# Optimization experiments

Measured on AMD Instinct MI355X. Metric: run time of the kernel, lower is better.

The kernel has to match this reference:

```python
import jax
import jax.numpy as jnp
from jax import lax

D_MODEL = 2048
BATCH = 4
SEQ = 2048
DEPTH = 1

GRID_W = 64
CTX_LEN = 256
HGRN_HEADS = 8
HGRN_HEAD_DIM = 128
HGRN_WIDTH = HGRN_HEADS * HGRN_HEAD_DIM
HGRN_CHUNK = 64
NA_HEADS = 8
NA_HEAD_DIM = 128
NA_WIDTH = NA_HEADS * NA_HEAD_DIM
WIN_R = 8
WIN_C = 16
ROPE_THETA = 10000.0
FFN_HIDDEN = 5632
CONV_W = 3
N_MOD = 6
EPS = 1e-6
IN_COLS = 5 * HGRN_WIDTH + 3 * NA_WIDTH + 2 * D_MODEL


def rmsnorm(x, g):
    xf = x.astype(jnp.float32)
    y = xf * lax.rsqrt(jnp.mean(xf * xf, axis=-1, keepdims=True) + EPS)
    return (y * g.astype(jnp.float32)).astype(x.dtype)


def modulate(h, shift, scale):
    return h * (1.0 + scale) + shift


def split_heads(t, n_heads):
    return t.reshape(t.shape[:-1] + (n_heads, t.shape[-1] // n_heads))


def split_columns(p):
    sizes = (HGRN_WIDTH,) * 5 + (NA_WIDTH,) * 3 + (D_MODEL, D_MODEL)
    outs, off = [], 0
    for s in sizes:
        outs.append(p[..., off:off + s])
        off += s
    return outs


def hgrn2_chunk_scan(q, logf, k, v, s0):
    bsz, L, nh, d = q.shape
    nc = L // HGRN_CHUNK

    def to_chunks(t):
        return t.reshape(bsz, nc, HGRN_CHUNK, nh, d).transpose(1, 0, 3, 2, 4)

    causal = jnp.tril(jnp.ones((HGRN_CHUNK, HGRN_CHUNK), dtype=bool))[:, :, None]

    def step(S, inp):
        qc, gc, kc, vc = inp
        cum = jnp.cumsum(gc, axis=2)
        o_inter = jnp.einsum('bhtk,bhkv->bhtv', qc * jnp.exp(cum), S)
        diff = cum[:, :, :, None, :] - cum[:, :, None, :, :]
        decay = jnp.where(causal, jnp.exp(jnp.where(causal, diff, 0.0)), 0.0)
        scores = jnp.einsum('bhtk,bhsk,bhtsk->bhts', qc, kc, decay)
        o_intra = jnp.einsum('bhts,bhsv->bhtv', scores, vc)
        last = cum[:, :, -1:, :]
        S_new = jnp.exp(last[:, :, 0, :])[..., None] * S + jnp.einsum('bhsk,bhsv->bhkv', kc * jnp.exp(last - cum), vc)
        return S_new, o_inter + o_intra

    s_fin, o = lax.scan(step, s0, (to_chunks(q), to_chunks(logf), to_chunks(k), to_chunks(v)))
    return o.transpose(1, 0, 3, 2, 4).reshape(bsz, L, nh, d), s_fin


def hgrn2_prep(q, f_logit, i_val, lb):
    f = lb + (1.0 - lb) * jax.nn.sigmoid(f_logit.astype(jnp.float32))
    return (split_heads(q.astype(jnp.float32), HGRN_HEADS),
            split_heads(jnp.log(f), HGRN_HEADS),
            split_heads(1.0 - f, HGRN_HEADS),
            split_heads(i_val.astype(jnp.float32), HGRN_HEADS))


def hgrn2_direction(ctx_in, lat_in, lb, reverse):
    ctx_t = hgrn2_prep(ctx_in[0], ctx_in[1], ctx_in[2], lb)
    lat_t = hgrn2_prep(lat_in[0], lat_in[1], lat_in[2], lb)
    if reverse:
        ctx_t = tuple(jnp.flip(t, axis=1) for t in ctx_t)
        lat_t = tuple(jnp.flip(t, axis=1) for t in lat_t)
    bsz = lat_t[0].shape[0]
    s0 = jnp.zeros((bsz, HGRN_HEADS, HGRN_HEAD_DIM, HGRN_HEAD_DIM), jnp.float32)
    o_ctx, s_ctx = hgrn2_chunk_scan(ctx_t[0], ctx_t[1], ctx_t[2], ctx_t[3], s0)
    o_lat, _ = hgrn2_chunk_scan(lat_t[0], lat_t[1], lat_t[2], lat_t[3], s_ctx)
    if reverse:
        o_ctx = jnp.flip(o_ctx, axis=1)
        o_lat = jnp.flip(o_lat, axis=1)
    return o_lat, o_ctx


def hgrn2_readout(o, g, norm_g, dtype):
    on = o * lax.rsqrt(jnp.mean(o * o, axis=-1, keepdims=True) + EPS) * norm_g.astype(jnp.float32)
    y = on.reshape(o.shape[:2] + (HGRN_WIDTH,)) * jax.nn.silu(g.astype(jnp.float32))
    return y.astype(dtype)


def qk_norm(t, g):
    tf = t.astype(jnp.float32)
    return tf * lax.rsqrt(jnp.mean(tf * tf, axis=-1, keepdims=True) + EPS) * g.astype(jnp.float32)


def axial_rope(t):
    L, d = t.shape[1], t.shape[-1]
    pos = jnp.arange(L, dtype=jnp.int32)
    row = (pos // GRID_W).astype(jnp.float32)
    col = (pos % GRID_W).astype(jnp.float32)
    half = d // 2
    nf = half // 2
    inv = ROPE_THETA ** (-jnp.arange(nf, dtype=jnp.float32) / nf)

    def rot(u, p):
        ang = p[:, None] * inv[None, :]
        cos = jnp.cos(ang)[None, :, None, :]
        sin = jnp.sin(ang)[None, :, None, :]
        u1, u2 = u[..., :nf], u[..., nf:]
        return jnp.concatenate([u1 * cos - u2 * sin, u1 * sin + u2 * cos], axis=-1)

    return jnp.concatenate([rot(t[..., :half], row), rot(t[..., half:], col)], axis=-1)


def neighbourhood_attention(q, k, v, k_ctx, v_ctx, rel_bias):
    bsz, L, nh, d = q.shape
    rows = L // GRID_W
    kr = min(WIN_R, rows)
    scale = d ** -0.5
    r = jnp.arange(rows)
    w = jnp.arange(GRID_W)
    row_start = jnp.clip(r - WIN_R // 2, 0, rows - kr)
    row_idx = row_start[:, None] + jnp.arange(kr)[None, :]
    col_start = jnp.clip(w - WIN_C // 2, 0, GRID_W - WIN_C)
    col_in = (w[None, :] >= col_start[:, None]) & (w[None, :] < col_start[:, None] + WIN_C)
    qg = q.reshape(bsz, rows, GRID_W, nh, d)
    kg = k.reshape(bsz, rows, GRID_W, nh, d)[:, row_idx]
    vg = v.reshape(bsz, rows, GRID_W, nh, d)[:, row_idx]
    s_band = jnp.einsum('brchd,brjwhd->bhrcjw', qg, kg).astype(jnp.float32) * scale
    dr = row_idx - r[:, None]
    dc = jnp.clip(w[None, :] - w[:, None], -(WIN_C - 1), WIN_C - 1)
    bias = rel_bias[:, (dr + WIN_R - 1)[:, None, :, None], (dc + WIN_C - 1)[None, :, None, :]]
    s_band = jnp.where(col_in[:, None, :], s_band + bias.astype(jnp.float32)[None], -jnp.inf)
    s_ctx = jnp.einsum('brchd,bnhd->bhrcn', qg, k_ctx).astype(jnp.float32) * scale
    n_band = kr * GRID_W
    s = jnp.concatenate([s_band.reshape(bsz, nh, rows, GRID_W, n_band), s_ctx], axis=-1)
    p = jax.nn.softmax(s, axis=-1)
    p_band = p[..., :n_band].reshape(bsz, nh, rows, GRID_W, kr, GRID_W)
    p_ctx = p[..., n_band:]
    o = jnp.einsum('bhrcjw,brjwhd->brchd', p_band, vg) + jnp.einsum('bhrcn,bnhd->brchd', p_ctx, v_ctx)
    return o.reshape(bsz, L, nh * d)


def context_attention(q, k, v):
    bsz, n, nh, d = q.shape
    s = jnp.einsum('bnhd,bmhd->bhnm', q, k).astype(jnp.float32) * (d ** -0.5)
    p = jax.nn.softmax(s, axis=-1)
    return jnp.einsum('bhnm,bmhd->bnhd', p, v).reshape(bsz, n, nh * d)


def branch_merge(y_a, y_b, gate_a, gate_b, w_a, w_b, w_o):
    z = jax.nn.sigmoid(gate_a) * (y_a @ w_a) + jax.nn.sigmoid(gate_b) * (y_b @ w_b)
    return z @ w_o


def dwconv_centred(u, w, b):
    L = u.shape[1]
    up = jnp.pad(u, ((0, 0), (1, 1), (0, 0)))
    return up[:, 0:L] * w[0] + up[:, 1:L + 1] * w[1] + up[:, 2:L + 2] * w[2] + b


def conv_ffn(h, w1, w3, cw, cb, w2):
    u = dwconv_centred(h @ w1, cw, cb)
    return (jax.nn.silu(u) * (h @ w3)) @ w2


def setup_inputs(seed: int = 0) -> dict:
    key = jax.random.key(seed)
    ks = jax.random.split(key, 24)

    def nrm(k, shape, scale):
        return jax.random.normal(k, shape, jnp.float32) * scale

    return {
        'x': nrm(ks[0], (BATCH, SEQ, D_MODEL), 1.0),
        'c': nrm(ks[1], (BATCH, D_MODEL), 1.0),
        'ctx': nrm(ks[2], (BATCH, CTX_LEN, D_MODEL), 1.0),
        'c_ctx': nrm(ks[3], (D_MODEL,), 1.0),
        'ada_w': nrm(ks[4], (DEPTH, D_MODEL, N_MOD * D_MODEL), D_MODEL ** -0.5),
        'ada_b': nrm(ks[5], (DEPTH, N_MOD * D_MODEL), 0.01),
        'norm1_g': 1.0 + nrm(ks[6], (DEPTH, D_MODEL), 0.02),
        'norm2_g': 1.0 + nrm(ks[7], (DEPTH, D_MODEL), 0.02),
        'w_in': nrm(ks[8], (DEPTH, D_MODEL, IN_COLS), D_MODEL ** -0.5),
        'hgrn_lb_logits': nrm(ks[9], (2, DEPTH + 1, HGRN_WIDTH), 0.5),
        'hgrn_norm_g': 1.0 + nrm(ks[10], (DEPTH, HGRN_HEAD_DIM), 0.02),
        'na_q_norm_g': 1.0 + nrm(ks[11], (DEPTH, NA_HEAD_DIM), 0.02),
        'na_k_norm_g': 1.0 + nrm(ks[12], (DEPTH, NA_HEAD_DIM), 0.02),
        'na_rel_bias': nrm(ks[13], (DEPTH, NA_HEADS, 2 * WIN_R - 1, 2 * WIN_C - 1), 0.1),
        'w_branch_a': nrm(ks[14], (DEPTH, HGRN_WIDTH, D_MODEL), HGRN_WIDTH ** -0.5),
        'w_branch_b': nrm(ks[15], (DEPTH, NA_WIDTH, D_MODEL), NA_WIDTH ** -0.5),
        'w_out': nrm(ks[16], (DEPTH, D_MODEL, D_MODEL), D_MODEL ** -0.5),
        'ffn_w1': nrm(ks[17], (DEPTH, D_MODEL, FFN_HIDDEN), D_MODEL ** -0.5),
        'ffn_w3': nrm(ks[18], (DEPTH, D_MODEL, FFN_HIDDEN), D_MODEL ** -0.5),
        'ffn_conv_w': nrm(ks[19], (DEPTH, CONV_W, FFN_HIDDEN), CONV_W ** -0.5),
        'ffn_conv_b': nrm(ks[20], (DEPTH, FFN_HIDDEN), 0.01),
        'ffn_w2': nrm(ks[21], (DEPTH, FFN_HIDDEN, D_MODEL), FFN_HIDDEN ** -0.5),
    }


def reference(x, c, ctx, c_ctx, ada_w, ada_b, norm1_g, norm2_g, w_in, hgrn_lb_logits, hgrn_norm_g,
              na_q_norm_g, na_k_norm_g, na_rel_bias, w_branch_a, w_branch_b, w_out,
              ffn_w1, ffn_w3, ffn_conv_w, ffn_conv_b, ffn_w2):
    lower_bounds = jnp.cumsum(jax.nn.softmax(hgrn_lb_logits.astype(jnp.float32), axis=1), axis=1)
    xc = ctx
    for l in range(DEPTH):
        last_layer = l == DEPTH - 1
        mod_l = jax.nn.silu(c) @ ada_w[l] + ada_b[l]
        mod_c = jax.nn.silu(c_ctx) @ ada_w[l] + ada_b[l]
        sh1, sc1, g1, sh2, sc2, g2 = [m[:, None, :] for m in jnp.split(mod_l, N_MOD, axis=-1)]
        sh1c, sc1c, g1c, sh2c, sc2c, g2c = jnp.split(mod_c, N_MOD, axis=-1)

        h = modulate(rmsnorm(x, norm1_g[l]), sh1, sc1)
        hc = modulate(rmsnorm(xc, norm1_g[l]), sh1c, sc1c)
        qa, fwa, fba, ia, ga, qn, kn, vn, gta, gtb = split_columns(h @ w_in[l])
        qa_c, fwa_c, fba_c, ia_c, ga_c, qn_c, kn_c, vn_c, gta_c, gtb_c = split_columns(hc @ w_in[l])

        o_lf, o_cf = hgrn2_direction((qa_c, fwa_c, ia_c), (qa, fwa, ia), lower_bounds[0, l], False)
        o_lb, o_cb = hgrn2_direction((qa_c, fba_c, ia_c), (qa, fba, ia), lower_bounds[1, l], True)
        y_a = hgrn2_readout(o_lf + o_lb, ga, hgrn_norm_g[l], x.dtype)

        q_n = axial_rope(qk_norm(split_heads(qn, NA_HEADS), na_q_norm_g[l]))
        k_n = axial_rope(qk_norm(split_heads(kn, NA_HEADS), na_k_norm_g[l]))
        v_n = split_heads(vn, NA_HEADS)
        k_c = qk_norm(split_heads(kn_c, NA_HEADS), na_k_norm_g[l])
        v_c = split_heads(vn_c, NA_HEADS)
        y_b = neighbourhood_attention(q_n, k_n, v_n, k_c, v_c, na_rel_bias[l]).astype(x.dtype)

        x_mid = x + g1 * branch_merge(y_a, y_b, gta, gtb, w_branch_a[l], w_branch_b[l], w_out[l])

        h2 = modulate(rmsnorm(x_mid, norm2_g[l]), sh2, sc2)
        x_new = x_mid + g2 * conv_ffn(h2, ffn_w1[l], ffn_w3[l], ffn_conv_w[l], ffn_conv_b[l], ffn_w2[l])

        if not last_layer:
            y_a_c = hgrn2_readout(o_cf + o_cb, ga_c, hgrn_norm_g[l], x.dtype)
            q_c = qk_norm(split_heads(qn_c, NA_HEADS), na_q_norm_g[l])
# ... rest of the reference not shown
```

## Files before the change

kernel.hip:

```cpp
#include <hip/hip_runtime.h>
#include <cstdio>
#include <cstdint>
#include <cmath>

__device__ __forceinline__ int lane_id() { int l; asm volatile("v_mbcnt_lo_u32_b32 %0, -1, 0\n\tv_mbcnt_hi_u32_b32 %0, -1, %0" : "=v"(l)); return l; }
__device__ __forceinline__ int tid_of(int wave_id) { int t = wave_id * 64 + lane_id(); asm volatile("" : "+v"(t)); return t; }
namespace pg8 {
#define PG8_LAS __attribute__((address_space(3)))
typedef unsigned short bf16_t;
typedef short bf16x8 __attribute__((ext_vector_type(8)));
typedef float f32x4 __attribute__((ext_vector_type(4)));
typedef unsigned u32x4 __attribute__((ext_vector_type(4)));
constexpr int BM = 256, BK = 64, HALF = 128, HTB = HALF * BK * 2  , STAGE_BYTES = 8 * HTB, NXCD = 8, WGM = 8;

__host__ __device__ __forceinline__ int lds_byte(int r, int c) { const int st = (r >> 4) * 2 + (c >> 5), rr = r & 15, cc = c & 31, ob = rr * 64 + cc * 2; return st * 1024 + (ob ^ (((ob >> 9) & 1) << 5)); }
__host__ __device__ __forceinline__ void stage_rc(int b, int& R, int& C) { const int st = b / 1024, sb = b % 1024, swz = sb ^ (((sb >> 9) & 1) << 5); R = (st >> 1) * 16 + swz / 64; C = (st & 1) * 32 + (swz % 64) / 2; }
__host__ __device__ __forceinline__ int perm32(int rho) { const int n = rho >> 4, i = rho & 15; return 8 * (i >> 2) + 4 * n + (i & 3); }

struct Unit { int pm, pn; };
struct Gemm { const bf16_t* A; const bf16_t* Bt; int M, N, K; };

struct StaticOrder {
    int nM, nN, nwg, G, c;
    __host__ __device__ void init(int M, int N, int G_, int c_) { nM = M / BM; nN = N / BM; nwg = nM * nN; G = G_; c = c_; }
    __host__ __device__ bool next(int i, Unit& u) const {
        const long L = (long)i * G + c; if (L >= nwg) return false;
        int wgid = (int)L; { const int q = nwg / NXCD, r = nwg % NXCD, xcd = wgid % NXCD, off = wgid / NXCD; wgid = (xcd < r ? xcd * (q + 1) : r * (q + 1) + (xcd - r) * q) + off; }
        const int nig = WGM * nN, gid = wgid / nig, fm = gid * WGM, gsz = (nM - fm) < WGM ? (nM - fm) : WGM;
        u.pm = fm + ((wgid % nig) % gsz); u.pn = (wgid % nig) / gsz; return true;
    }
    __device__ __forceinline__ void a_ready(const Unit&) const {}
    __device__ __forceinline__ void done(const Unit&) const {}
};

template <class Epi, class Sched, bool ALIGN_EPI = false, bool SP2 = false>
__device__ __forceinline__ void gemm_phase(PG8_LAS unsigned char* lds, const Gemm g, const Sched& S, const Epi& E, const int wave_id_in) {
    int tid_o = tid_of(wave_id_in);
    const int tid = tid_o, wid = __builtin_amdgcn_readfirstlane(tid >> 6), lane = tid & 63, wr = wid >> 2, wc = wid & 3, fr = lane & 15, fq = lane >> 4;
    const int K = g.K, nt = K / BK;
    unsigned voffA[2], voffB[2];
#pragma unroll
    for (int i = 0; i < 2; ++i) { int R, C; stage_rc(tid * 16 + i * 8192, R, C); const int Rb = Epi::PERM ? ((R & ~31) + perm32(R & 31)) : R;
        voffA[i] = (unsigned)(R * K + C) * 2u; voffB[i] = (unsigned)(Rb * K + C) * 2u; }
    const size_t kstep = (size_t)(BK * 2);
    const size_t hstep = (size_t)HALF * K * 2;
    const size_t tstep = 2 * hstep;
    const unsigned ldsw = (unsigned)wid * 1024u;
    const int aoff = lds_byte(wr * 64 + fr, fq * 8), boff = lds_byte(wc * 32 + fr, fq * 8);
#define PG8_SA(b, h) (((b) * 2 + (h)) * HTB)
#define PG8_SB(b, h) ((4 + (b) * 2 + (h)) * HTB)
#define PG8_STAGE(bufoff, gbase, voff) do { _Pragma("unroll") for (int _i = 0; _i < 2; ++_i) \
        __builtin_amdgcn_global_load_lds((const unsigned*)((const char*)(gbase) + (voff)[_i]), (PG8_LAS unsigned*)(lds + (bufoff) + ldsw + _i * 8192), 16, 0, 0); } while (0)
#define PG8_LDA(dst, b, h) do { _Pragma("unroll") for (int m = 0; m < 4; ++m) _Pragma("unroll") for (int k = 0; k < 2; ++k) dst[m][k] = *(const PG8_LAS bf16x8*)(lds + PG8_SA(b, h) + aoff + m * 2048 + k * 1024); } while (0)
#define PG8_LDB(dst, b, h) do { _Pragma("unroll") for (int n = 0; n < 2; ++n) _Pragma("unroll") for (int k = 0; k < 2; ++k) dst[n][k] = *(const PG8_LAS bf16x8*)(lds + PG8_SB(b, h) + boff + n * 2048 + k * 1024); } while (0)
#define PG8_MMA(ai, bj, At, Bt) do { __builtin_amdgcn_s_setprio(1); _Pragma("unroll") for (int m = 0; m < 4; ++m) _Pragma("unroll") for (int n = 0; n < 2; ++n) _Pragma("unroll") for (int k = 0; k < 2; ++k) \
        acc[ai][bj][m][n] = __builtin_amdgcn_mfma_f32_16x16x32_bf16(Bt[n][k], At[m][k], acc[ai][bj][m][n], 0, 0, 0); __builtin_amdgcn_s_setprio(0); } while (0)
#define PG8_WAIT_V(n) asm volatile("s_waitcnt vmcnt(" #n ")" ::: "memory")
#define PG8_WAIT_L(n) asm volatile("s_waitcnt lgkmcnt(" #n ")" ::: "memory")
#define PG8_BAR __builtin_amdgcn_s_barrier()
#define PG8_SCHED __builtin_amdgcn_sched_barrier(0)
    Unit cur, nxt; int ui = 0;
    if (!S.next(0, cur)) return;
    f32x4 acc[2][2][4][2];
#pragma unroll
    for (int a = 0; a < 2; ++a)
#pragma unroll
        for (int b = 0; b < 2; ++b)
#pragma unroll
            for (int m = 0; m < 4; ++m)
#pragma unroll
                for (int n = 0; n < 2; ++n) acc[a][b][m][n] = (f32x4){0.f, 0.f, 0.f, 0.f};
    bf16x8 At[4][2], B0[2][2], B1[2][2];
    const char* cA = (const char*)g.A + (size_t)cur.pm * tstep; const char* cB = (const char*)g.Bt + (size_t)cur.pn * tstep;
    S.a_ready(cur);
    if constexpr (SP2) {
        PG8_STAGE(PG8_SB(0, 0), cB, voffB); PG8_STAGE(PG8_SB(0, 1), cB + hstep, voffB); PG8_STAGE(PG8_SA(0, 0), cA, voffA); PG8_STAGE(PG8_SA(0, 1), cA + hstep, voffA);
        if (wr == 1) PG8_BAR;
        PG8_WAIT_V(2); PG8_BAR;
        PG8_STAGE(PG8_SB(1, 0), cB + kstep, voffB); PG8_STAGE(PG8_SA(1, 0), cA + kstep, voffA); PG8_STAGE(PG8_SB(1, 1), cB + hstep + kstep, voffB);
        PG8_WAIT_V(6); PG8_BAR;
    } else {
        PG8_STAGE(PG8_SB(0, 0), cB, voffB); PG8_STAGE(PG8_SA(0, 0), cA, voffA); PG8_STAGE(PG8_SB(0, 1), cB + hstep, voffB); PG8_STAGE(PG8_SA(0, 1), cA + hstep, voffA);
        if (wr == 1) PG8_BAR;
        PG8_WAIT_V(4); PG8_BAR;
        PG8_STAGE(PG8_SB(1, 0), cB + kstep, voffB); PG8_STAGE(PG8_SA(1, 0), cA + kstep, voffA); PG8_STAGE(PG8_SB(1, 1), cB + hstep + kstep, voffB);
        PG8_WAIT_V(6); PG8_BAR;
    }
    for (;;) {
        const bool has_next = S.next(ui + 1, nxt);
        const char* nA = has_next ? (const char*)g.A + (size_t)nxt.pm * tstep : cA; const char* nB = has_next ? (const char*)g.Bt + (size_t)nxt.pn * tstep : cB;
        for (int t = 0; t < nt; t += 2) {
            const bool last = (t == nt - 2);
            const char* a1 = cA + (size_t)(t + 1) * kstep;
            const char* a2 = last ? nA : cA + (size_t)(t + 2) * kstep; const char* b2 = last ? nB : cB + (size_t)(t + 2) * kstep;
            const char* a3 = a2 + kstep; const char* b3 = b2 + kstep;
            if (last && has_next) S.a_ready(nxt);
            if constexpr (SP2) {
            PG8_LDB(B0, 0, 0); PG8_LDB(B1, 0, 1); PG8_SCHED; PG8_LDA(At, 0, 0); PG8_STAGE(PG8_SA(1, 1), a1 + hstep, voffA);
            PG8_WAIT_V(8); PG8_WAIT_L(0); PG8_BAR; PG8_MMA(0, 0, At, B0); PG8_MMA(0, 1, At, B1); PG8_BAR; PG8_SCHED;
            PG8_LDA(At, 0, 1); PG8_STAGE(PG8_SB(0, 0), b2, voffB); PG8_STAGE(PG8_SB(0, 1), b2 + hstep, voffB); PG8_STAGE(PG8_SA(0, 0), a2, voffA);
            PG8_WAIT_V(8); PG8_WAIT_L(0); PG8_BAR; PG8_MMA(1, 0, At, B0); PG8_MMA(1, 1, At, B1); PG8_BAR; PG8_SCHED;
            PG8_LDB(B0, 1, 0); PG8_LDB(B1, 1, 1); PG8_SCHED; PG8_LDA(At, 1, 0); PG8_STAGE(PG8_SA(0, 1), a2 + hstep, voffA);
            PG8_WAIT_V(8); PG8_WAIT_L(0); PG8_BAR; PG8_MMA(0, 0, At, B0); PG8_MMA(0, 1, At, B1); PG8_BAR; PG8_SCHED;
            PG8_LDA(At, 1, 1); PG8_STAGE(PG8_SB(1, 0), b3, voffB); PG8_STAGE(PG8_SB(1, 1), b3 + hstep, voffB); PG8_STAGE(PG8_SA(1, 0), a3, voffA);
            PG8_WAIT_V(8); PG8_WAIT_L(0); PG8_BAR; PG8_MMA(1, 0, At, B0); PG8_MMA(1, 1, At, B1); PG8_BAR; PG8_SCHED;
            } else {
            PG8_LDB(B0, 0, 0); PG8_SCHED; PG8_LDA(At, 0, 0); PG8_STAGE(PG8_SA(1, 1), a1 + hstep, voffA);
            PG8_WAIT_L(8); PG8_BAR; PG8_WAIT_L(0); PG8_MMA(0, 0, At, B0); PG8_BAR; PG8_SCHED;
            PG8_LDB(B1, 0, 1); PG8_STAGE(PG8_SB(0, 0), b2, voffB);
            PG8_BAR; PG8_WAIT_L(0); PG8_MMA(0, 1, At, B1); PG8_BAR;
            PG8_LDA(At, 0, 1); PG8_STAGE(PG8_SA(0, 0), a2, voffA);
            PG8_BAR; PG8_WAIT_L(0); PG8_MMA(1, 0, At, B0); PG8_BAR; PG8_SCHED;
            PG8_STAGE(PG8_SB(0, 1), b2 + hstep, voffB);
            PG8_WAIT_V(6); PG8_BAR; PG8_MMA(1, 1, At, B1); PG8_BAR;
            PG8_LDB(B0, 1, 0); PG8_SCHED; PG8_LDA(At, 1, 0); PG8_STAGE(PG8_SA(0, 1), a2 + hstep, voffA);
            PG8_WAIT_L(8); PG8_BAR; PG8_WAIT_L(0); PG8_MMA(0, 0, At, B0); PG8_BAR; PG8_SCHED;
            PG8_LDB(B1, 1, 1); PG8_STAGE(PG8_SB(1, 0), b3, voffB);
            PG8_BAR; PG8_WAIT_L(0); PG8_MMA(0, 1, At, B1); PG8_BAR;
            PG8_LDA(At, 1, 1); PG8_STAGE(PG8_SA(1, 0), a3, voffA);
            PG8_BAR; PG8_WAIT_L(0); PG8_MMA(1, 0, At, B0); PG8_BAR; PG8_SCHED;
            PG8_STAGE(PG8_SB(1, 1), b3 + hstep, voffB);
            PG8_WAIT_V(6); PG8_BAR; PG8_MMA(1, 1, At, B1); PG8_BAR;
            }
        }
        if constexpr (ALIGN_EPI) { if (wr == 0) PG8_BAR; }
        if constexpr (!Epi::AFTER_DRAIN) { E(acc, cur, wr, wc, fr, fq); S.done(cur); }
        if (!has_next) break;
#pragma unroll
        for (int a = 0; a < 2; ++a)
#pragma unroll
            for (int b = 0; b < 2; ++b)
#pragma unroll
                for (int m = 0; m < 4; ++m)
#pragma unroll
                    for (int n = 0; n < 2; ++n) acc[a][b][m][n] = (f32x4){0.f, 0.f, 0.f, 0.f};
        cur = nxt; cA = nA; cB = nB; ++ui;
        if constexpr (ALIGN_EPI) { if (wr == 1) PG8_BAR; }
    }
    PG8_WAIT_V(0);
    if constexpr (!ALIGN_EPI) { if (wr == 0) PG8_BAR; }
    PG8_BAR;
    if constexpr (Epi::AFTER_DRAIN) { E.fused(acc, cur, wr, wc, fr, fq, lds, wid, lane); S.done(cur); }
#undef PG8_SA
#undef PG8_SB
#undef PG8_STAGE
#undef PG8_LDA
#undef PG8_LDB
#undef PG8_MMA
#undef PG8_WAIT_V
#undef PG8_WAIT_L
#undef PG8_BAR
#undef PG8_SCHED
}
}

constexpr int D_MODEL = 2048, BATCH = 4, SEQ = 2048, CTX = 256, GRID_W = 64, NHEAD = 8, HD = 128, WA = 1024;
constexpr int FFN = 5632, IN_COLS = 12288, NMOD = 6;
constexpr int ML = BATCH * SEQ;
constexpr int MC = BATCH * CTX;
constexpr int MT = ML + MC;
constexpr float EPS = 1e-6f;
constexpr int NTHREADS = 512;
constexpr int VT_PITCH = SEQ + CTX;

typedef unsigned short bf16;
typedef float f32x4 __attribute__((ext_vector_type(4)));
typedef unsigned u32x2 __attribute__((ext_vector_type(2)));
typedef unsigned u32x4 __attribute__((ext_vector_type(4)));
#define LAS __attribute__((address_space(3)))

typedef float f32x2_t __attribute__((ext_vector_type(2)));
typedef __bf16 bf16x2_t __attribute__((ext_vector_type(2)));
__device__ __forceinline__ unsigned pk2(float lo, float hi) { const f32x2_t v = {lo, hi}; const bf16x2_t b = __builtin_convertvector(v, bf16x2_t); return __builtin_bit_cast(unsigned, b); }
// ... 185 lines not shown

struct EpiInProj {
    static constexpr bool PERM = false, AFTER_DRAIN = false;
    unsigned char* ws; LAS unsigned char* lds; const float* qg; const float* kg;
    __device__ __forceinline__ void operator()(const f32x4 (&acc)[2][2][4][2], const pg8::Unit& u, int wr, int wc, int fr, int fq) const {
        const int seg = u.pn >> 2;
        const bool ctxrow = u.pm >= ML / 256;
        const float* lb = (const float*)(ws + WS_LB);
        if (seg == 1 || seg == 2) {
            float* F = (float*)(ws + (seg == 1 ? WS_FW : WS_FB)); const float* lbd = lb + (seg - 1) * WA;
            EPI_LOOP_BEGIN
                const int c = col - seg * WA; const f32x4 l = *(const f32x4*)(lbd + c); f32x4 o;
                o.x = logf(l.x + (1.0f - l.x) * sigmoidf_(v.x)); o.y = logf(l.y + (1.0f - l.y) * sigmoidf_(v.y));
                o.z = logf(l.z + (1.0f - l.z) * sigmoidf_(v.z)); o.w = logf(l.w + (1.0f - l.w) * sigmoidf_(v.w));
                *(f32x4*)(F + (size_t)row * WA + c) = o;
            EPI_LOOP_END
        } else if (seg == 7) {
            bf16* VT = (bf16*)(ws + WS_VN);
            EPI_LOOP_BEGIN
                const int c = col - 7 * WA; const int hh = c >> 7, d = c & 127;
                int bb, tok; if (row < ML) { bb = row / SEQ; tok = row % SEQ; } else { bb = (row - ML) / CTX; tok = SEQ + (row - ML) % CTX; }
                bf16* o = VT + ((size_t)(bb * NHEAD + hh) * HD + d) * VT_PITCH + tok;
                o[0] = (bf16)f2bf(v.x); o[VT_PITCH] = (bf16)f2bf(v.y); o[2 * VT_PITCH] = (bf16)f2bf(v.z); o[3 * VT_PITCH] = (bf16)f2bf(v.w);
            EPI_LOOP_END
        } else if (seg == 5 || seg == 6) {
            if (ctxrow && seg == 5) return;
            LAS float* ssq = (LAS float*)(lds + 131072);
            const float* gn = (seg == 5) ? qg : kg; const float* rt = (const float*)(ws + WS_ROPE);
            bf16* O = (bf16*)(ws + (seg == 5 ? WS_QN : WS_KN));
#pragma unroll
            for (int ai = 0; ai < 2; ++ai)
#pragma unroll
                for (int m = 0; m < 4; ++m)
#pragma unroll
                    for (int bj = 0; bj < 2; ++bj) { const f32x4 a = acc[ai][bj][m][0], b = acc[ai][bj][m][1];
                        float sq = (a.x * a.x + a.y * a.y) + (a.z * a.z + a.w * a.w) + (b.x * b.x + b.y * b.y) + (b.z * b.z + b.w * b.w);
                        sq += __shfl_xor(sq, 16); sq += __shfl_xor(sq, 32);
                        if (fq == 0) ssq[((ai * 128 + wr * 64 + m * 16 + fr) * 2 + bj) * 4 + wc] = sq; }
            asm volatile("s_waitcnt lgkmcnt(0)" ::: "memory"); __builtin_amdgcn_s_barrier(); asm volatile("" ::: "memory");
            const int H = wc >> 1, jj = 16 * (wc & 1) + 4 * fq;
            const f32x4 g0 = *(const f32x4*)(gn + 64 * H + jj), g1 = *(const f32x4*)(gn + 64 * H + 32 + jj);
#pragma unroll
            for (int ai = 0; ai < 2; ++ai)
#pragma unroll
                for (int m = 0; m < 4; ++m) { const int rl = ai * 128 + wr * 64 + m * 16 + fr; const int row = u.pm * 256 + rl;
                    f32x4 cs = (f32x4){1.f, 1.f, 1.f, 1.f}, sn = (f32x4){0.f, 0.f, 0.f, 0.f};
                    if (!ctxrow) { const int t = row & (SEQ - 1); const int pos = (H == 0) ? (t >> 6) : (t & 63); cs = *(const f32x4*)(rt + pos * 32 + jj); sn = *(const f32x4*)(rt + 2048 + pos * 32 + jj); }
#pragma unroll
                    for (int bj = 0; bj < 2; ++bj) { const f32x4 s4 = *(const LAS f32x4*)(ssq + (rl * 2 + bj) * 4);
                        const float rstd = 1.0f / sqrtf(((s4.x + s4.y) + (s4.z + s4.w)) * (1.0f / HD) + EPS);
                        const f32x4 u1 = acc[ai][bj][m][0] * rstd * g0, u2 = acc[ai][bj][m][1] * rstd * g1;
                        const f32x4 o1 = u1 * cs - u2 * sn, o2 = u1 * sn + u2 * cs;
                        bf16* op = O + (size_t)row * WA + (u.pn & 3) * 256 + bj * 128 + wc * 32 + fq * 4;
                        u32x2 w1; w1.x = pk2(o1.x, o1.y); w1.y = pk2(o1.z, o1.w); *(u32x2*)op = w1;
                        u32x2 w2; w2.x = pk2(o2.x, o2.y); w2.y = pk2(o2.z, o2.w); *(u32x2*)(op + 16) = w2; }
                    asm volatile("" ::: "memory"); }
            asm volatile("s_waitcnt lgkmcnt(0)" ::: "memory"); __builtin_amdgcn_s_barrier(); asm volatile("" ::: "memory");
        } else if (seg == 0 || seg == 3) {
            if (ctxrow && seg == 0) return;
            bf16* O = (bf16*)(ws + (seg == 0 ? WS_QA : WS_IA));
            EPI_LOOP_BEGIN
                const int c = col - seg * WA; u32x2 o; o.x = pk2(v.x, v.y); o.y = pk2(v.z, v.w);
                *(u32x2*)(O + (size_t)row * WA + c) = o;
            EPI_LOOP_END
        } else if (seg == 4) {
            if (ctxrow) return;
            bf16* O = (bf16*)(ws + WS_GA);
            EPI_LOOP_BEGIN
                const int c = col - seg * WA; u32x2 o; o.x = pk2(siluf_(v.x), siluf_(v.y)); o.y = pk2(siluf_(v.z), siluf_(v.w));
                *(u32x2*)(O + (size_t)row * WA + c) = o;
            EPI_LOOP_END
        } else {
            if (ctxrow) return;
            const bool isa = seg < 10;
            bf16* O = (bf16*)(ws + (isa ? WS_GTA : WS_GTB)); const int cbase = isa ? 8 * WA : 10 * WA;
            EPI_LOOP_BEGIN
                const int c = col - cbase; u32x2 o; o.x = pk2(sigmoidf_(v.x), sigmoidf_(v.y)); o.y = pk2(sigmoidf_(v.z), sigmoidf_(v.w));
                *(u32x2*)(O + (size_t)row * D_MODEL + c) = o;
            EPI_LOOP_END
        }
    }
};

struct EpiMergeA {
    static constexpr bool PERM = false, AFTER_DRAIN = false;
    unsigned char* ws; float* tmp;
    __device__ __forceinline__ void operator()(const f32x4 (&acc)[2][2][4][2], const pg8::Unit& u, int wr, int wc, int fr, int fq) const {
        const bf16* G = (const bf16*)(ws + WS_GTA);
        EPI_LOOP_BEGIN
            const u32x2 g = *(const u32x2*)(G + (size_t)row * D_MODEL + col);
            f32x4 o; o.x = bflo(g.x) * v.x; o.y = bfhi(g.x) * v.y; o.z = bflo(g.y) * v.z; o.w = bfhi(g.y) * v.w;
            *(f32x4*)(tmp + (size_t)row * D_MODEL + col) = o;
        EPI_LOOP_END
    }
};
struct EpiMergeB {
    static constexpr bool PERM = false, AFTER_DRAIN = false;
    unsigned char* ws; const float* tmp;
    __device__ __forceinline__ void operator()(const f32x4 (&acc)[2][2][4][2], const pg8::Unit& u, int wr, int wc, int fr, int fq) const {
        const bf16* G = (const bf16*)(ws + WS_GTB); bf16* Z = (bf16*)(ws + WS_Z);
        EPI_LOOP_BEGIN
            const u32x2 g = *(const u32x2*)(G + (size_t)row * D_MODEL + col);
            const f32x4 t = *(const f32x4*)(tmp + (size_t)row * D_MODEL + col);
            u32x2 o; o.x = pk2(t.x + bflo(g.x) * v.x, t.y + bfhi(g.x) * v.y); o.y = pk2(t.z + bflo(g.y) * v.z, t.w + bfhi(g.y) * v.w);
            *(u32x2*)(Z + (size_t)row * D_MODEL + col) = o;
        EPI_LOOP_END
    }
};
struct EpiOutProj {
    static constexpr bool PERM = false, AFTER_DRAIN = false;
    unsigned char* ws; const float* x; const float* norm2_g; float* out;
    __device__ __forceinline__ void operator()(const f32x4 (&acc)[2][2][4][2], const pg8::Unit& u, int wr, int wc, int fr, int fq) const {
        const float* mod = (const float*)(ws + WS_MOD); bf16* XMG = (bf16*)(ws + WS_XMG); float* rowsq = (float*)(ws + WS_ROWSQ);
        const int b = (u.pm * 256) / SEQ;
        const float* g1 = mod + (size_t)b * IN_COLS + 2 * D_MODEL, *sc2 = mod + (size_t)b * IN_COLS + 4 * D_MODEL;
#pragma unroll
        for (int ai = 0; ai < 2; ++ai)
#pragma unroll
            for (int m = 0; m < 4; ++m) { const int row = u.pm * 256 + ai * 128 + wr * 64 + m * 16 + fr; float ss = 0.f;
#pragma unroll
                for (int bj = 0; bj < 2; ++bj)
#pragma unroll
                    for (int n = 0; n < 2; ++n) { const int col = u.pn * 256 + bj * 128 + wc * 32 + n * 16 + fq * 4; const f32x4 v = acc[ai][bj][m][n];
                        const f32x4 xv = *(const f32x4*)(x + (size_t)row * D_MODEL + col), g = *(const f32x4*)(g1 + col);
                        const f32x4 xm = xv + g * v;
                        *(f32x4*)(out + (size_t)row * D_MODEL + col) = xm;
                        ss += (xm.x * xm.x + xm.y * xm.y) + (xm.z * xm.z + xm.w * xm.w);
                        const f32x4 ng = *(const f32x4*)(norm2_g + col), s2 = *(const f32x4*)(sc2 + col);
                        const f32x4 h = xm * ng * (s2 + 1.0f);
                        u32x2 o; o.x = pk2(h.x, h.y); o.y = pk2(h.z, h.w);
                        *(u32x2*)(XMG + (size_t)row * D_MODEL + col) = o; }
                ss += __shfl_xor(ss, 16); ss += __shfl_xor(ss, 32);
                if (fq == 0) atomicAdd(rowsq + row, ss); }
    }
};
__device__ __forceinline__ float dpp_ror1(float v) { return __builtin_bit_cast(float, __builtin_amdgcn_update_dpp(0, __builtin_bit_cast(int, v), 0x121, 0xf, 0xf, false)); }
__device__ __forceinline__ float dpp_rol1(float v) { return __builtin_bit_cast(float, __builtin_amdgcn_update_dpp(0, __builtin_bit_cast(int, v), 0x12f, 0xf, 0xf, false)); }
__device__ __forceinline__ f32x4 ror1_4(const f32x4 v) { return (f32x4){dpp_ror1(v.x), dpp_ror1(v.y), dpp_ror1(v.z), dpp_ror1(v.w)}; }
__device__ __forceinline__ f32x4 rol1_4(const f32x4 v) { return (f32x4){dpp_rol1(v.x), dpp_rol1(v.y), dpp_rol1(v.z), dpp_rol1(v.w)}; }
struct EpiFfnUp {
    static constexpr bool PERM = false, AFTER_DRAIN = false;
    unsigned char* ws; LAS unsigned char* lds; const float* cw; const float* cb;
    __device__ __forceinline__ void operator()(const f32x4 (&acc_c)[2][2][4][2], const pg8::Unit& u, int wr, int wc, int fr, int fq) const {
        f32x4 (&acc)[2][2][4][2] = const_cast<f32x4 (&)[2][2][4][2]>(acc_c);
        const float* rowsq = (const float*)(ws + WS_ROWSQ); bf16* ACT = (bf16*)(ws + WS_ACT); float* HALO = (float*)(ws + WS_HALO) + (size_t)u.pm * 6 * FFN;
        const int b = (u.pm * 256) / SEQ; const float* bias2 = (const float*)(ws + WS_BIAS2) + (size_t)b * 2 * FFN + u.pn * 256;
        const int cl = wc * 32 + fq * 4, ch0 = u.pn * 128 + cl;
        LAS float* X = (LAS float*)(lds + 131072);
#pragma unroll
        for (int ai = 0; ai < 2; ++ai)
#pragma unroll
            for (int m = 0; m < 4; ++m) { const int row = u.pm * 256 + ai * 128 + wr * 64 + m * 16 + fr;
                const float rstd = 1.0f / sqrtf(rowsq[row] * (1.0f / D_MODEL) + EPS);
#pragma unroll
                for (int bj = 0; bj < 2; ++bj)
#pragma unroll
                    for (int n = 0; n < 2; ++n) acc[ai][bj][m][n] = acc[ai][bj][m][n] * rstd + *(const f32x4*)(bias2 + bj * 128 + cl + 16 * n); }
#pragma unroll
        for (int ai = 0; ai < 2; ++ai) { const int bi = 2 * ai + wr;
            if (fr == 0) {
#pragma unroll
                for (int n = 0; n < 2; ++n) *(LAS f32x4*)(X + (bi * 2 + 0) * 128 + cl + 16 * n) = acc[ai][0][0][n]; }
            if (fr == 15) {
#pragma unroll
                for (int n = 0; n < 2; ++n) *(LAS f32x4*)(X + (bi * 2 + 1) * 128 + cl + 16 * n) = acc[ai][0][3][n]; } }
        asm volatile("s_waitcnt lgkmcnt(0)" ::: "memory"); __builtin_amdgcn_s_barrier(); asm volatile("" ::: "memory");
        if (wr == 0 && fr < 2) {
#pragma unroll
            for (int n = 0; n < 2; ++n) { *(f32x4*)(HALO + (size_t)fr * FFN + ch0 + 16 * n) = acc[0][0][0][n]; if (fr == 0) *(f32x4*)(HALO + (size_t)4 * FFN + ch0 + 16 * n) = acc[0][1][0][n]; } }
        if (wr == 1 && fr >= 14) {
#pragma unroll
            for (int n = 0; n < 2; ++n) { *(f32x4*)(HALO + (size_t)(fr - 12) * FFN + ch0 + 16 * n) = acc[1][0][3][n]; if (fr == 15) *(f32x4*)(HALO + (size_t)5 * FFN + ch0 + 16 * n) = acc[1][1][3][n]; } }
#pragma unroll
        for (int n = 0; n < 2; ++n) {
            const f32x4 w0 = *(const f32x4*)(cw + ch0 + 16 * n), w1 = *(const f32x4*)(cw + FFN + ch0 + 16 * n), w2 = *(const f32x4*)(cw + 2 * FFN + ch0 + 16 * n), cbv = *(const f32x4*)(cb + ch0 + 16 * n);
#pragma unroll
            for (int ai = 0; ai < 2; ++ai) { const int bi = 2 * ai + wr;
                const f32x4 xprev = (bi > 0) ? *(const LAS f32x4*)(X + ((bi - 1) * 2 + 1) * 128 + cl + 16 * n) : (f32x4){0.f, 0.f, 0.f, 0.f};
                const f32x4 xnext = (bi < 3) ? *(const LAS f32x4*)(X + ((bi + 1) * 2 + 0) * 128 + cl + 16 * n) : (f32x4){0.f, 0.f, 0.f, 0.f};
#pragma unroll
                for (int m = 0; m < 4; ++m) { const f32x4 cur = acc[ai][0][m][n];
                    const f32x4 pu = (m > 0) ? ror1_4(acc[ai][0][m > 0 ? m - 1 : 0][n]) : xprev; const f32x4 ps = ror1_4(cur);
                    const f32x4 nd = (m < 3) ? rol1_4(acc[ai][0][m < 3 ? m + 1 : 3][n]) : xnext; const f32x4 ns = rol1_4(cur);
                    const f32x4 prev = (fr > 0) ? ps : pu, next = (fr < 15) ? ns : nd;
                    const f32x4 uu = w0 * prev + w1 * cur + w2 * next + cbv; const f32x4 gt = acc[ai][1][m][n];
                    f32x4 r; r.x = siluf_(uu.x) * gt.x; r.y = siluf_(uu.y) * gt.y; r.z = siluf_(uu.z) * gt.z; r.w = siluf_(uu.w) * gt.w;
                    const int rl = ai * 128 + wr * 64 + m * 16 + fr;
                    if (rl != 0 && rl != 255) { u32x2 o; o.x = pk2(r.x, r.y); o.y = pk2(r.z, r.w); *(u32x2*)(ACT + (size_t)(u.pm * 256 + rl) * FFN + ch0 + 16 * n) = o; } } } }
    }
// ... 406 lines not shown
                    const u32x2 lo = *(const LAS u32x2*)pr; u32x2 hi = (u32x2){0u, 0u};
                    if (2 * sp + 1 <= I) hi = *(const LAS u32x2*)(pr + 32);
                    o = __builtin_amdgcn_mfma_f32_16x16x32_bf16(cat8u(lo, hi), vf[sp], o, 0, 0, 0);
                }
#pragma unroll
                for (int j = 0; j < 4; ++j) orow[(long)(16 * I + 4 * g + j) * ost] = (bf16)f2bf(o[j]);
            }
        }
#pragma unroll
        for (int blk = 0; blk < 8; ++blk) {
            const f32x4 d4 = *(const LAS f32x4*)(bb + SB_D + (16 * blk + 4 * g) * 4);
            f32x4 s = S[blk] * d4;
#pragma unroll
            for (int sp = 0; sp < 2; ++sp) {
                const LAS unsigned char* kp = bb + SB_KD + (16 * blk + li) * HP + (32 * sp + 4 * g) * 2;
                s = __builtin_amdgcn_mfma_f32_16x16x32_bf16(cat8u(*(const LAS u32x2*)kp, *(const LAS u32x2*)(kp + 32)), vf[sp], s, 0, 0, 0);
            }
            S[blk] = s;
        }
        if (c + 1 < NCH) HS_STORE(c + 1, (uu + 1) & 1);
        if (c + 3 < NCH) HS_LOAD(c + 3, (uu + 1) & 1);
        ATT_BAR();
    } }
#undef HS_LOAD
#undef HS_STORE
    __syncthreads();
}

__device__ __forceinline__ void phase_readout(const Params& p, int vb, int nb) {
    const int tid = tid_of(p.wave_id), lane = tid & 63, wave = p.wave_id;
    const bf16* OF = (const bf16*)p.out; const bf16* OB = OF + (size_t)ML * WA; const bf16* GA = (const bf16*)(p.ws + WS_GA);
    bf16* YA = (bf16*)p.out + (size_t)2 * ML * WA;
    for (int it = vb * 8 + wave; it < ML * NHEAD; it += nb * 8) {
        const int row = it / NHEAD, h = it % NHEAD; const size_t off = (size_t)row * WA + h * HD + 2 * lane;
        const unsigned a = *(const unsigned*)(OF + off), b = *(const unsigned*)(OB + off), g = *(const unsigned*)(GA + off);
        const float o0 = bflo(a) + bflo(b), o1 = bfhi(a) + bfhi(b);
        const float rstd = 1.0f / sqrtf(wave_sum(o0 * o0 + o1 * o1) * (1.0f / HD) + EPS);
        const float y0 = o0 * rstd * p.hgrn_norm_g[2 * lane] * bflo(g), y1 = o1 * rstd * p.hgrn_norm_g[2 * lane + 1] * bfhi(g);
        *(unsigned*)(YA + off) = pk2(y0, y1);
    }
}

__device__ __forceinline__ void phase_bias2(const Params& p, int vb, int nb) {
    const int tid = tid_of(p.wave_id); const float* mod = (const float*)(p.ws + WS_MOD); float* bias2 = (float*)(p.ws + WS_BIAS2);
    constexpr int NCC = 2 * FFN / 512, NKC = D_MODEL / 64;
    for (int item = vb; item < NCC * NKC; item += nb) {
        const int cc = item % NCC, kc = item / NCC; const int col = cc * 512 + tid;
        const float* W = (col < FFN) ? p.w1 + col : p.w3 + (col - FFN);
        float a0 = 0.f, a1 = 0.f, a2 = 0.f, a3 = 0.f;
#pragma unroll 8
        for (int k = kc * 64; k < kc * 64 + 64; ++k) { const float w = W[(size_t)k * FFN];
            a0 += w * mod[0 * IN_COLS + 3 * D_MODEL + k]; a1 += w * mod[1 * IN_COLS + 3 * D_MODEL + k]; a2 += w * mod[2 * IN_COLS + 3 * D_MODEL + k]; a3 += w * mod[3 * IN_COLS + 3 * D_MODEL + k]; }
        atomicAdd(bias2 + 0 * 2 * FFN + col, a0); atomicAdd(bias2 + 1 * 2 * FFN + col, a1); atomicAdd(bias2 + 2 * 2 * FFN + col, a2); atomicAdd(bias2 + 3 * 2 * FFN + col, a3);
    }
}

constexpr int LDS_MISC_OFF = 145408;
constexpr int LDS_BYTES = 146432;
static_assert(WS_BAR + XCD_BAR_WORDS * 4 <= WS_ROWSQ, "barrier words inside ctl");

#if defined(__HIP_DEVICE_COMPILE__)
#define LOAD_P() Params p; { const __attribute__((address_space(4))) Params* q_ = (const __attribute__((address_space(4))) Params*)__builtin_amdgcn_kernarg_segment_ptr(); asm volatile("" : "+s"(q_)); \
    p = *q_; p.wave_id = wave_id; } unsigned char* ws = p.ws; (void)ws
#else
#define LOAD_P() Params p = p_in; p.wave_id = wave_id; unsigned char* ws = p.ws; (void)ws
#endif
__global__ void __launch_bounds__(NTHREADS, 2) mega_fwd(Params p_in) {
    const int wave_id = __builtin_amdgcn_readfirstlane((int)(threadIdx.x >> 6));
    extern __shared__ __attribute__((aligned(16))) unsigned char lds_raw[];
    LAS unsigned char* lds = (LAS unsigned char*)lds_raw;
    const int nb = gridDim.x;
    const int vb = (nb % 8 == 0) ? ((int)(blockIdx.x % 8) * (nb / 8) + (int)(blockIdx.x / 8)) : (int)blockIdx.x;
    const int bx = blockIdx.x;
    volatile LAS unsigned* misc = (volatile LAS unsigned*)(lds + LDS_MISC_OFF);
    if (wave_id == 0) misc[lane_id()] = 0u;
    __syncthreads();
    XcdBarrier bar = xcd_barrier_post((unsigned*)(p_in.ws + WS_BAR), misc + 8, wave_id);
#define GRID_BAR() xcd_barrier(bar)

    { LOAD_P(); phase_mod(p, lds, vb, nb); __syncthreads(); phase_wconv_in(p, lds, vb * 8 + wave_id, nb * 8); }
    GRID_BAR();
    { LOAD_P(); phase_h(p, vb, nb); }
    GRID_BAR();
    { LOAD_P(); pg8::Gemm g{(const bf16*)(ws + WS_H), (const bf16*)(ws + WS_WINT), MT, IN_COLS, D_MODEL}; pg8::StaticOrder S; S.init(MT, IN_COLS, nb, bx);
      EpiInProj E{ws, lds, p.q_norm_g, p.k_norm_g}; pg8::gemm_phase<EpiInProj, pg8::StaticOrder, true, true>(lds, g, S, E, wave_id); }
    GRID_BAR();
    { LOAD_P(); hgrn_prep(p, lds, vb, nb); }
    GRID_BAR();
    { LOAD_P();
      if (bx < 2 * BATCH * NHEAD) hgrn_scan(p, lds, bx);
      __syncthreads();
      phase_attn(p, lds);
      if (bx >= 2 * BATCH * NHEAD) phase_wconv_rest(p, lds, (bx - 2 * BATCH * NHEAD) * 8 + wave_id, (nb - 2 * BATCH * NHEAD) * 8); }
    GRID_BAR();
    { LOAD_P(); phase_readout(p, vb, nb); }
    GRID_BAR();
    { LOAD_P(); pg8::Gemm g{(const bf16*)p.out + (size_t)2 * ML * WA, (const bf16*)(ws + WS_WAT), ML, D_MODEL, WA}; pg8::StaticOrder S; S.init(ML, D_MODEL, nb, bx);
      EpiMergeA E{ws, (float*)(ws + WS_T1)}; pg8::gemm_phase<EpiMergeA, pg8::StaticOrder, true, true>(lds, g, S, E, wave_id); }
    GRID_BAR();
    { LOAD_P(); pg8::Gemm g{(const bf16*)p.out + (size_t)3 * ML * WA, (const bf16*)(ws + WS_WBT), ML, D_MODEL, WA}; pg8::StaticOrder S; S.init(ML, D_MODEL, nb, bx);
      EpiMergeB E{ws, (const float*)(ws + WS_T1)}; pg8::gemm_phase<EpiMergeB, pg8::StaticOrder, true, true>(lds, g, S, E, wave_id); }
    GRID_BAR();
    { LOAD_P(); pg8::Gemm g{(const bf16*)(ws + WS_Z), (const bf16*)(ws + WS_WOT), ML, D_MODEL, D_MODEL}; pg8::StaticOrder S; S.init(ML, D_MODEL, nb, bx);
      EpiOutProj E{ws, p.x, p.norm2_g, p.out}; pg8::gemm_phase<EpiOutProj, pg8::StaticOrder, true, true>(lds, g, S, E, wave_id); }
    GRID_BAR();
    { LOAD_P(); pg8::Gemm g{(const bf16*)(ws + WS_XMG), (const bf16*)(ws + WS_W13T), ML, 2 * FFN, D_MODEL}; pg8::StaticOrder S; S.init(ML, 2 * FFN, nb, bx);
      EpiFfnUp E{ws, lds, p.conv_w, p.conv_b}; pg8::gemm_phase<EpiFfnUp, pg8::StaticOrder, true, true>(lds, g, S, E, wave_id); }
    GRID_BAR();
    { LOAD_P(); { pg8::StaticOrder S0; S0.init(ML, D_MODEL, nb, bx); pg8::Unit u0; const int tid = tid_of(wave_id); for (int i = 0; S0.next(i, u0); ++i) halo_fix(p, u0.pm, tid); }
      asm volatile("s_waitcnt vmcnt(0)" ::: "memory"); __syncthreads();
      pg8::Gemm g{(const bf16*)(ws + WS_ACT), (const bf16*)(ws + WS_W2T), ML, D_MODEL, FFN}; pg8::StaticOrder S; S.init(ML, D_MODEL, nb, bx);
      EpiFfnDown E{ws, p.out}; pg8::gemm_phase<EpiFfnDown, pg8::StaticOrder, true, true>(lds, g, S, E, wave_id); }
#undef GRID_BAR
}

extern "C" void kernel_launch(void* const* d_in, const int* in_sizes, int n_in, void* d_out, int out_size, void* d_ws, size_t ws_size, hipStream_t stream) {
    static int grid = 0;
    if (grid == 0) {
        if (n_in != 22 || ws_size < WS_END || out_size != ML * D_MODEL) { fprintf(stderr, "kernel_launch: bad inputs (n_in %d, out %d, ws %zu, need %zu)\n", n_in, out_size, ws_size, (size_t)WS_END); grid = -1; return; }
        int dev = 0, cus = 0, per_cu = 0;
        if (hipGetDevice(&dev) != hipSuccess || hipDeviceGetAttribute(&cus, hipDeviceAttributeMultiprocessorCount, dev) != hipSuccess) { grid = -1; return; }
        if (hipFuncSetAttribute((const void*)mega_fwd, hipFuncAttributeMaxDynamicSharedMemorySize, LDS_BYTES) != hipSuccess) { fprintf(stderr, "kernel_launch: hipFuncSetAttribute failed\n"); grid = -1; return; }
        if (hipOccupancyMaxActiveBlocksPerMultiprocessor(&per_cu, (const void*)mega_fwd, NTHREADS, LDS_BYTES) != hipSuccess || per_cu < 1) { fprintf(stderr, "kernel_launch: occupancy query says %d blocks/CU\n", per_cu); (void)hipGetLastError(); grid = -1; return; }
        grid = cus;
        fprintf(stderr, "kernel_launch: grid %d (cus %d, occupancy %d/CU)\n", grid, cus, per_cu);
    }
    if (grid < 0) return;
    Params p{};
    const float** f = (const float**)&p;
    for (int i = 0; i < 22; ++i) f[i] = (const float*)d_in[i];
    p.out = (float*)d_out; p.ws = (unsigned char*)d_ws;
    (void)hipMemsetAsync((char*)d_ws + WS_CTL, 0, CTL_ZERO_BYTES, stream);
    hipLaunchKernelGGL(mega_fwd, dim3(grid), dim3(NTHREADS), LDS_BYTES, stream, p);
}
```

Before: 1.442 ms.

## Trim context-row in-proj tiles, fuse merge GEMMs, move weight conversion earlier

The input projection now runs its full tile grid only over latent rows. Context rows get a custom order that visits just the column tiles the context path needs (HGRN and K/V slices), which avoids computing unused context outputs. The two branch-merge GEMMs become one phase: each block handles the branch-A and branch-B tile of the same output tile back to back, removing one grid barrier. The remaining weight-conversion work moves into the in-proj phase on blocks left idle by the context units. Correctness depends on the chosen column indices matching exactly what the context path consumes, and on the A and B units of a tile running in order on the same block.

```diff
diff --git a/kernel.hip b/kernel.hip
--- a/kernel.hip
+++ b/kernel.hip
@@ -17,7 +17,7 @@
 __host__ __device__ __forceinline__ void stage_rc(int b, int& R, int& C) { const int st = b / 1024, sb = b % 1024, swz = sb ^ (((sb >> 9) & 1) << 5); R = (st >> 1) * 16 + swz / 64; C = (st & 1) * 32 + (swz % 64) / 2; }
 __host__ __device__ __forceinline__ int perm32(int rho) { const int n = rho >> 4, i = rho & 15; return 8 * (i >> 2) + 4 * n + (i & 3); }
 
-struct Unit { int pm, pn; };
+struct Unit { int pm, pn, br; };
 struct Gemm { const bf16_t* A; const bf16_t* Bt; int M, N, K; };
 
 struct StaticOrder {
@@ -27,8 +27,10 @@
         const long L = (long)i * G + c; if (L >= nwg) return false;
         int wgid = (int)L; { const int q = nwg / NXCD, r = nwg % NXCD, xcd = wgid % NXCD, off = wgid / NXCD; wgid = (xcd < r ? xcd * (q + 1) : r * (q + 1) + (xcd - r) * q) + off; }
         const int nig = WGM * nN, gid = wgid / nig, fm = gid * WGM, gsz = (nM - fm) < WGM ? (nM - fm) : WGM;
-        u.pm = fm + ((wgid % nig) % gsz); u.pn = (wgid % nig) / gsz; return true;
-    }
+        u.pm = fm + ((wgid % nig) % gsz); u.pn = (wgid % nig) / gsz; u.br = 0; return true;
+    }
+    __device__ __forceinline__ const char* a_base(const Gemm& g, const Unit& u, size_t tstep) const { return (const char*)g.A + (size_t)u.pm * tstep; }
+    __device__ __forceinline__ const char* b_base(const Gemm& g, const Unit& u, size_t tstep) const { return (const char*)g.Bt + (size_t)u.pn * tstep; }
     __device__ __forceinline__ void a_ready(const Unit&) const {}
     __device__ __forceinline__ void done(const Unit&) const {}
 };
@@ -71,7 +73,7 @@
 #pragma unroll
                 for (int n = 0; n < 2; ++n) acc[a][b][m][n] = (f32x4){0.f, 0.f, 0.f, 0.f};
     bf16x8 At[4][2], B0[2][2], B1[2][2];
-    const char* cA = (const char*)g.A + (size_t)cur.pm * tstep; const char* cB = (const char*)g.Bt + (size_t)cur.pn * tstep;
+    const char* cA = S.a_base(g, cur, tstep); const char* cB = S.b_base(g, cur, tstep);
     S.a_ready(cur);
     if constexpr (SP2) {
         PG8_STAGE(PG8_SB(0, 0), cB, voffB); PG8_STAGE(PG8_SB(0, 1), cB + hstep, voffB); PG8_STAGE(PG8_SA(0, 0), cA, voffA); PG8_STAGE(PG8_SA(0, 1), cA + hstep, voffA);
@@ -88,7 +90,7 @@
     }
     for (;;) {
         const bool has_next = S.next(ui + 1, nxt);
-        const char* nA = has_next ? (const char*)g.A + (size_t)nxt.pm * tstep : cA; const char* nB = has_next ? (const char*)g.Bt + (size_t)nxt.pn * tstep : cB;
+        const char* nA = has_next ? S.a_base(g, nxt, tstep) : cA; const char* nB = has_next ? S.b_base(g, nxt, tstep) : cB;
         for (int t = 0; t < nt; t += 2) {
             const bool last = (t == nt - 2);
             const char* a1 = cA + (size_t)(t + 1) * kstep;
@@ -440,29 +442,39 @@
     }
 };
 
-struct EpiMergeA {
+constexpr int CTX_UNITS = (MC / 256) * 20;
+struct InProjOrder : pg8::StaticOrder {
+    __device__ bool next(int i, pg8::Unit& u) const {
+        if (pg8::StaticOrder::next(i, u)) return true;
+        const long L = (long)i * G + c - nwg; if (L < 0 || L >= CTX_UNITS) return false;
+        const int t = (int)L, j = t % 20; u.pm = ML / 256 + t / 20; u.pn = (j < 12) ? 4 + j : 12 + j; u.br = 0; return true; }
+};
+struct MergeOrder : pg8::StaticOrder {
+    const bf16* A1; const bf16* B1;
+    __device__ bool next(int i, pg8::Unit& u) const { if (!pg8::StaticOrder::next(i >> 1, u)) return false; u.br = i & 1; return true; }
+    __device__ __forceinline__ const char* a_base(const pg8::Gemm& g, const pg8::Unit& u, size_t tstep) const { return (const char*)(u.br ? A1 : g.A) + (size_t)u.pm * tstep; }
+    __device__ __forceinline__ const char* b_base(const pg8::Gemm& g, const pg8::Unit& u, size_t tstep) const { return (const char*)(u.br ? B1 : g.Bt) + (size_t)u.pn * tstep; }
+};
+struct EpiMerge {
     static constexpr bool PERM = false, AFTER_DRAIN = false;
     unsigned char* ws; float* tmp;
     __device__ __forceinline__ void operator()(const f32x4 (&acc)[2][2][4][2], const pg8::Unit& u, int wr, int wc, int fr, int fq) const {
-        const bf16* G = (const bf16*)(ws + WS_GTA);
-        EPI_LOOP_BEGIN
-            const u32x2 g = *(const u32x2*)(G + (size_t)row * D_MODEL + col);
-            f32x4 o; o.x = bflo(g.x) * v.x; o.y = bfhi(g.x) * v.y; o.z = bflo(g.y) * v.z; o.w = bfhi(g.y) * v.w;
-            *(f32x4*)(tmp + (size_t)row * D_MODEL + col) = o;
-        EPI_LOOP_END
-    }
-};
-struct EpiMergeB {
-    static constexpr bool PERM = false, AFTER_DRAIN = false;
-    unsigned char* ws; const float* tmp;
-    __device__ __forceinline__ void operator()(const f32x4 (&acc)[2][2][4][2], const pg8::Unit& u, int wr, int wc, int fr, int fq) const {
-        const bf16* G = (const bf16*)(ws + WS_GTB); bf16* Z = (bf16*)(ws + WS_Z);
-        EPI_LOOP_BEGIN
-            const u32x2 g = *(const u32x2*)(G + (size_t)row * D_MODEL + col);
-            const f32x4 t = *(const f32x4*)(tmp + (size_t)row * D_MODEL + col);
-            u32x2 o; o.x = pk2(t.x + bflo(g.x) * v.x, t.y + bfhi(g.x) * v.y); o.y = pk2(t.z + bflo(g.y) * v.z, t.w + bfhi(g.y) * v.w);
-            *(u32x2*)(Z + (size_t)row * D_MODEL + col) = o;
-        EPI_LOOP_END
+        if (u.br == 0) {
+            const bf16* G = (const bf16*)(ws + WS_GTA);
+            EPI_LOOP_BEGIN
+                const u32x2 g = *(const u32x2*)(G + (size_t)row * D_MODEL + col);
+                f32x4 o; o.x = bflo(g.x) * v.x; o.y = bfhi(g.x) * v.y; o.z = bflo(g.y) * v.z; o.w = bfhi(g.y) * v.w;
+                *(f32x4*)(tmp + (size_t)row * D_MODEL + col) = o;
+            EPI_LOOP_END
+        } else {
+            const bf16* G = (const bf16*)(ws + WS_GTB); bf16* Z = (bf16*)(ws + WS_Z);
+            EPI_LOOP_BEGIN
+                const u32x2 g = *(const u32x2*)(G + (size_t)row * D_MODEL + col);
+                const f32x4 t = *(const f32x4*)(tmp + (size_t)row * D_MODEL + col);
+                u32x2 o; o.x = pk2(t.x + bflo(g.x) * v.x, t.y + bfhi(g.x) * v.y); o.y = pk2(t.z + bflo(g.y) * v.z, t.w + bfhi(g.y) * v.w);
+                *(u32x2*)(Z + (size_t)row * D_MODEL + col) = o;
+            EPI_LOOP_END
+        }
     }
 };
 struct EpiOutProj {
@@ -1035,24 +1047,24 @@
     GRID_BAR();
     { LOAD_P(); phase_h(p, vb, nb); }
     GRID_BAR();
-    { LOAD_P(); pg8::Gemm g{(const bf16*)(ws + WS_H), (const bf16*)(ws + WS_WINT), MT, IN_COLS, D_MODEL}; pg8::StaticOrder S; S.init(MT, IN_COLS, nb, bx);
-      EpiInProj E{ws, lds, p.q_norm_g, p.k_norm_g}; pg8::gemm_phase<EpiInProj, pg8::StaticOrder, true, true>(lds, g, S, E, wave_id); }
+    { LOAD_P(); pg8::Gemm g{(const bf16*)(ws + WS_H), (const bf16*)(ws + WS_WINT), MT, IN_COLS, D_MODEL}; InProjOrder S; S.init(ML, IN_COLS, nb, bx);
+      EpiInProj E{ws, lds, p.q_norm_g, p.k_norm_g}; pg8::gemm_phase<EpiInProj, InProjOrder, true, true>(lds, g, S, E, wave_id);
+      const int nfree = nb - CTX_UNITS;
+      if (nfree >= 64) { if (bx >= CTX_UNITS) phase_wconv_rest(p, lds, (bx - CTX_UNITS) * 8 + wave_id, nfree * 8); }
+      else phase_wconv_rest(p, lds, bx * 8 + wave_id, nb * 8); }
     GRID_BAR();
     { LOAD_P(); hgrn_prep(p, lds, vb, nb); }
     GRID_BAR();
     { LOAD_P();
       if (bx < 2 * BATCH * NHEAD) hgrn_scan(p, lds, bx);
       __syncthreads();
-      phase_attn(p, lds);
-      if (bx >= 2 * BATCH * NHEAD) phase_wconv_rest(p, lds, (bx - 2 * BATCH * NHEAD) * 8 + wave_id, (nb - 2 * BATCH * NHEAD) * 8); }
+      phase_attn(p, lds); }
     GRID_BAR();
     { LOAD_P(); phase_readout(p, vb, nb); }
     GRID_BAR();
-    { LOAD_P(); pg8::Gemm g{(const bf16*)p.out + (size_t)2 * ML * WA, (const bf16*)(ws + WS_WAT), ML, D_MODEL, WA}; pg8::StaticOrder S; S.init(ML, D_MODEL, nb, bx);
-      EpiMergeA E{ws, (float*)(ws + WS_T1)}; pg8::gemm_phase<EpiMergeA, pg8::StaticOrder, true, true>(lds, g, S, E, wave_id); }
-    GRID_BAR();
-    { LOAD_P(); pg8::Gemm g{(const bf16*)p.out + (size_t)3 * ML * WA, (const bf16*)(ws + WS_WBT), ML, D_MODEL, WA}; pg8::StaticOrder S; S.init(ML, D_MODEL, nb, bx);
-      EpiMergeB E{ws, (const float*)(ws + WS_T1)}; pg8::gemm_phase<EpiMergeB, pg8::StaticOrder, true, true>(lds, g, S, E, wave_id); }
+    { LOAD_P(); pg8::Gemm g{(const bf16*)p.out + (size_t)2 * ML * WA, (const bf16*)(ws + WS_WAT), ML, D_MODEL, WA};
+      MergeOrder S; S.init(ML, D_MODEL, nb, bx); S.A1 = (const bf16*)p.out + (size_t)3 * ML * WA; S.B1 = (const bf16*)(ws + WS_WBT);
+      EpiMerge E{ws, (float*)(ws + WS_T1)}; pg8::gemm_phase<EpiMerge, MergeOrder, true, true>(lds, g, S, E, wave_id); }
     GRID_BAR();
     { LOAD_P(); pg8::Gemm g{(const bf16*)(ws + WS_Z), (const bf16*)(ws + WS_WOT), ML, D_MODEL, D_MODEL}; pg8::StaticOrder S; S.init(ML, D_MODEL, nb, bx);
       EpiOutProj E{ws, p.x, p.norm2_g, p.out}; pg8::gemm_phase<EpiOutProj, pg8::StaticOrder, true, true>(lds, g, S, E, wave_id); }
```

Result: faster. 1.409 ms (-2.3%).
